# Kernel optimization log

Hardware: AMD Instinct MI355X
Metric: run time of the kernel (lower is better)

## Reference

```python
"""Hybrid bidirectional encoder trunk (one layer), applied with shared weights to two request batches.

Layer:  u = RMSNorm(x)
        z = u @ w_in   (one combined projection; columns split into
                        attention q|k|v for 3 dilated head groups, RG-LRU x-branch, RG-LRU gate branch,
                        attention merge gate, recurrent merge gate)
        A = dilated sliding-window attention (groups (128,1),(512,4),(2048,16); T5 relative bias;
            groups combined per head slot by their softmax denominators) -> @ w_attn_o (D_MODEL)
        R = centred width-4 depthwise conv -> bidirectional RG-LRU (separate gate/decay params per
            direction, directions summed) * gelu(gate branch) -> @ w_rnn_o (D_MODEL)
        x = x + (sigmoid(g_A) * A + sigmoid(g_R) * R) @ w_out
        x = x + squared-ReLU MLP(RMSNorm(x))
 final RMSNorm.
Inputs : x_prompt (BATCH, SEQ, D_MODEL), x_sample (DEC_BATCH, DEC_SEQ, D_MODEL), weights.
Outputs: (y_prompt (BATCH, SEQ, D_MODEL), y_sample (DEC_BATCH, DEC_SEQ, D_MODEL)).
"""
import math
import jax, jax.numpy as jnp
from jax import lax

D_MODEL = 2048
BATCH = 16
SEQ = 2048
DEPTH = 1
DEC_BATCH = 4
DEC_SEQ = 4096

HEAD_DIM = 128
HEADS_PER_GROUP = 4
DILATED_GROUPS = ((128, 1), (512, 4), (2048, 16))
N_GROUPS = len(DILATED_GROUPS)
N_ATTN_HEADS = N_GROUPS * HEADS_PER_GROUP
ATTN_W = N_ATTN_HEADS * HEAD_DIM
ATTN_OUT_W = HEADS_PER_GROUP * HEAD_DIM
NUM_BUCKETS = 32
REL_MAX_DIST = 1024
LRU_W = 1536
LRU_BLOCKS = 12
LRU_BLOCK_W = LRU_W // LRU_BLOCKS
LRU_C = 8.0
CONV_W = 4
D_FF = 4 * D_MODEL
NORM_EPS = 1e-6
NEG_INF = -1e30
D_IN = 3 * ATTN_W + 2 * LRU_W + 2 * D_MODEL
SPLIT_POINTS = (ATTN_W, 2 * ATTN_W, 3 * ATTN_W, 3 * ATTN_W + LRU_W,
                3 * ATTN_W + 2 * LRU_W, 3 * ATTN_W + 2 * LRU_W + D_MODEL)


def _rmsnorm(x, g):
    xf = x.astype(jnp.float32)
    y = xf * lax.rsqrt(jnp.mean(xf * xf, axis=-1, keepdims=True) + NORM_EPS)
    return (y * g.astype(jnp.float32)).astype(x.dtype)


def _t5_bucket(rel):
    """Bidirectional T5 bucket of signed token distance rel = key_pos - query_pos (int32)."""
    half = NUM_BUCKETS // 2
    max_exact = half // 2
    n = jnp.abs(rel)
    nf = jnp.maximum(n, 1).astype(jnp.float32)
    large = max_exact + (jnp.log(nf / max_exact) / math.log(REL_MAX_DIST / max_exact)
                         * (half - max_exact)).astype(jnp.int32)
    large = jnp.minimum(large, half - 1)
    return jnp.where(rel > 0, half, 0) + jnp.where(n < max_exact, n, large)


def _dilated_group(q, k, v, bias_tab, window, dil):
    """q,k,v: (B, S, H, hd); bias_tab: (NUM_BUCKETS, H).
    Each query attends to positions at offsets j*dil, |j| <= window/(2*dil).
    Returns normalised output (B, S, H, hd) f32 and log-denominator (B, S, H) f32."""
    B, S, H, hd = q.shape
    L = S // dil
    C = window // (2 * dil)
    N = B * dil

    def fold(t):
        return t.reshape(B, L, dil, H, hd).transpose(0, 2, 1, 3, 4).reshape(N, L, H, hd)

    q, k, v = fold(q), fold(k), fold(v)
    nb = -(-L // C)
    Lp = nb * C
    qb = jnp.pad(q, ((0, 0), (0, Lp - L), (0, 0), (0, 0))).reshape(N, nb, C, H, hd)

    def band(t):
        tp = jnp.pad(t, ((0, 0), (C, Lp - L + C), (0, 0), (0, 0))).reshape(N, nb + 2, C, H, hd)
        return jnp.concatenate([tp[:, :-2], tp[:, 1:-1], tp[:, 2:]], axis=2)

    kb, vb = band(k), band(v)
    s = jnp.einsum('nbqhd,nbkhd->nbhqk', qb, kb).astype(jnp.float32) * (HEAD_DIM ** -0.5)
    qi = jnp.arange(C, dtype=jnp.int32)[:, None]
    ki = jnp.arange(3 * C, dtype=jnp.int32)[None, :] - C
    rel = ki - qi
    key_idx = jnp.arange(nb, dtype=jnp.int32)[:, None, None] * C + ki[None]
    valid = (jnp.abs(rel) <= C)[None] & (key_idx >= 0) & (key_idx < L)
    bias = bias_tab.astype(jnp.float32)[_t5_bucket(rel * dil)].transpose(2, 0, 1)
    s = jnp.where(valid[None, :, None], s + bias[None, None], NEG_INF)
    m = jnp.max(s, axis=-1)
    p = jnp.exp(s - m[..., None])
    l = jnp.sum(p, axis=-1)
    o = jnp.einsum('nbhqk,nbkhd->nbqhd', p, vb.astype(jnp.float32))
    o = o / l.transpose(0, 1, 3, 2)[..., None]
    lse = (m + jnp.log(l)).transpose(0, 1, 3, 2)
    o = o.reshape(N, Lp, H, hd)[:, :L]
    lse = lse.reshape(N, Lp, H)[:, :L]
    o = o.reshape(B, dil, L, H, hd).transpose(0, 2, 1, 3, 4).reshape(B, S, H, hd)
    lse = lse.reshape(B, dil, L, H).transpose(0, 2, 1, 3).reshape(B, S, H)
    return o, lse


def _centred_conv(x, w, b):
    """Depthwise conv over sequence, taps at offsets -2..+1. x: (B,S,W), w: (CONV_W, W)."""
    S = x.shape[1]
    left = CONV_W // 2
    xp = jnp.pad(x, ((0, 0), (left, CONV_W - 1 - left), (0, 0)))
    y = b
    for t in range(CONV_W):
        y = y + xp[:, t:t + S] * w[t]
    return y


def _block_diag(x, w, b):
    B, S, _ = x.shape
    xb = x.reshape(B, S, LRU_BLOCKS, LRU_BLOCK_W)
    return jnp.einsum('bsni,nij->bsnj', xb, w.astype(jnp.float32)).reshape(B, S, LRU_W) + b.astype(jnp.float32)


def _lin_combine(e1, e2):
    a1, b1 = e1
    a2, b2 = e2
    return a1 * a2, a2 * b1 + b2


def _rglru(x, wa, ba, wx, bx, lam):
    """Forward-direction RG-LRU over axis 1. x: (B,S,LRU_W) f32."""
    r = jax.nn.sigmoid(_block_diag(x, wa, ba))
    i = jax.nn.sigmoid(_block_diag(x, wx, bx))
    log_a = -LRU_C * r * jax.nn.softplus(-lam.astype(jnp.float32))
    a = jnp.exp(log_a)
    u = jnp.sqrt(-jnp.expm1(2.0 * log_a)) * (i * x)
    _, h = lax.associative_scan(_lin_combine, (a, u), axis=1)
    return h


def _mixer(u, rel_bias, w_in, conv_w, conv_b, lru_wa, lru_ba, lru_wx, lru_bx, lru_lambda,
           w_attn_o, w_rnn_o, w_out):
    B, S, _ = u.shape
    z = u @ w_in
    q, k, v, rx, ry, g_attn, g_rnn = jnp.split(z, SPLIT_POINTS, axis=-1)
    q = q.reshape(B, S, N_ATTN_HEADS, HEAD_DIM)
    k = k.reshape(B, S, N_ATTN_HEADS, HEAD_DIM)
    v = v.reshape(B, S, N_ATTN_HEADS, HEAD_DIM)
    outs, lses = [], []
    for g, (window, dil) in enumerate(DILATED_GROUPS):
        hs = slice(g * HEADS_PER_GROUP, (g + 1) * HEADS_PER_GROUP)
        o, lse = _dilated_group(q[:, :, hs], k[:, :, hs], v[:, :, hs], rel_bias[:, hs], window, dil)
        outs.append(o)
        lses.append(lse)
    wts = jax.nn.softmax(jnp.stack(lses), axis=0)
    attn = jnp.sum(wts[..., None] * jnp.stack(outs), axis=0).reshape(B, S, ATTN_OUT_W).astype(u.dtype)

    xc = _centred_conv(rx.astype(jnp.float32), conv_w.astype(jnp.float32), conv_b.astype(jnp.float32))
    h_fwd = _rglru(xc, lru_wa[0], lru_ba[0], lru_wx[0], lru_bx[0], lru_lambda[0])
    h_bwd = jnp.flip(_rglru(jnp.flip(xc, axis=1), lru_wa[1], lru_ba[1], lru_wx[1], lru_bx[1],
                            lru_lambda[1]), axis=1)
    rnn = ((h_fwd + h_bwd) * jax.nn.gelu(ry.astype(jnp.float32))).astype(u.dtype)

    merged = jax.nn.sigmoid(g_attn) * (attn @ w_attn_o) + jax.nn.sigmoid(g_rnn) * (rnn @ w_rnn_o)
    return merged @ w_out


def _mlp(u, w1, w2):
    return jnp.square(jax.nn.relu(u @ w1)) @ w2


def setup_inputs(seed: int = 0) -> dict:
    key = jax.random.key(seed)
    ks = jax.random.split(key, 24)
    f32 = jnp.float32
    nrm = lambda k, shape, scale: jax.random.normal(k, shape, f32) * scale
    u = jax.random.uniform(ks[12], (DEPTH, 2, LRU_W), f32, minval=0.9, maxval=0.999)
    a0 = u ** (1.0 / LRU_C)
    lru_lambda = jnp.log(a0) - jnp.log1p(-a0)
    return {
        "x_prompt": nrm(ks[0], (BATCH, SEQ, D_MODEL), 1.0),
        "x_sample": nrm(ks[1], (DEC_BATCH, DEC_SEQ, D_MODEL), 1.0),
        "rel_bias": nrm(ks[2], (NUM_BUCKETS, N_ATTN_HEADS), 0.5),
        "norm_mix_g": 1.0 + nrm(ks[3], (DEPTH, D_MODEL), 0.05),
        "w_in": nrm(ks[4], (DEPTH, D_MODEL, D_IN), D_MODEL ** -0.5),
        "conv_w": nrm(ks[5], (DEPTH, CONV_W, LRU_W), 0.5),
        "conv_b": nrm(ks[6], (DEPTH, LRU_W), 0.05),
        "lru_wa": nrm(ks[7], (DEPTH, 2, LRU_BLOCKS, LRU_BLOCK_W, LRU_BLOCK_W), LRU_BLOCK_W ** -0.5),
        "lru_ba": nrm(ks[8], (DEPTH, 2, LRU_W), 0.1),
        "lru_wx": nrm(ks[9], (DEPTH, 2, LRU_BLOCKS, LRU_BLOCK_W, LRU_BLOCK_W), LRU_BLOCK_W ** -0.5),
        "lru_bx": nrm(ks[10], (DEPTH, 2, LRU_W), 0.1),
        "lru_lambda": lru_lambda,
        "w_attn_o": nrm(ks[13], (DEPTH, ATTN_OUT_W, D_MODEL), ATTN_OUT_W ** -0.5),
        "w_rnn_o": nrm(ks[14], (DEPTH, LRU_W, D_MODEL), LRU_W ** -0.5),
        "w_out": nrm(ks[15], (DEPTH, D_MODEL, D_MODEL), D_MODEL ** -0.5),
        "norm_mlp_g": 1.0 + nrm(ks[16], (DEPTH, D_MODEL), 0.05),
        "w_mlp_in": nrm(ks[17], (DEPTH, D_MODEL, D_FF), D_MODEL ** -0.5),
        "w_mlp_out": nrm(ks[18], (DEPTH, D_FF, D_MODEL), D_FF ** -0.5),
        "norm_final_g": 1.0 + nrm(ks[19], (D_MODEL,), 0.05),
    }


def reference(x_prompt, x_sample, rel_bias, norm_mix_g, w_in, conv_w, conv_b, lru_wa, lru_ba,
              lru_wx, lru_bx, lru_lambda, w_attn_o, w_rnn_o, w_out, norm_mlp_g, w_mlp_in,
              w_mlp_out, norm_final_g):
    def trunk(x):
        for l in range(DEPTH):
            x = x + _mixer(_rmsnorm(x, norm_mix_g[l]), rel_bias, w_in[l], conv_w[l], conv_b[l],
                           lru_wa[l], lru_ba[l], lru_wx[l], lru_bx[l], lru_lambda[l],
                           w_attn_o[l], w_rnn_o[l], w_out[l])
            x = x + _mlp(_rmsnorm(x, norm_mlp_g[l]), w_mlp_in[l], w_mlp_out[l])
        return _rmsnorm(x, norm_final_g)

    y_prompt = trunk(x_prompt)
    y_sample = trunk(x_sample)
    return (y_prompt, y_sample)
```

## Files before the change

### kernel.hip

```cpp
#include <hip/hip_runtime.h>
#include <hip/hip_cooperative_groups.h>
#include <cstdio>
#include <cstdint>
namespace cg = cooperative_groups;

#ifndef MK_MULTI
#define MK_MULTI 0
#endif

constexpr int DM = 2048, CH = 16384, NCH = 3;
constexpr int DIN = 11776;
constexpr int C_Q = 0, C_K = 1536, C_V = 3072, C_RX = 4608, C_RY = 6144, C_GA = 7680, C_GR = 9728;
constexpr int DFF = 8192, AW = 512, LW = 1536;
constexpr float NORM_EPS = 1e-6f;
constexpr float LOG2E = 1.4426950408889634f;
constexpr float QSCALE = 0.08838834764831845f * 1.4426950408889634f;

namespace pg8 {
#define PG8_LAS __attribute__((address_space(3)))
typedef unsigned short bf16_t;
typedef short bf16x8 __attribute__((ext_vector_type(8)));
typedef float f32x4 __attribute__((ext_vector_type(4)));
typedef unsigned u32x4 __attribute__((ext_vector_type(4)));
constexpr int BM = 256, BK = 64, HALF = 128, HTB = HALF * BK * 2  , STAGE_BYTES = 8 * HTB, NXCD = 8, WGM = 8;
// ... 136 lines not shown
#define PG8_BAR __builtin_amdgcn_s_barrier()
#define PG8_SCHED __builtin_amdgcn_sched_barrier(0)
    Unit cur, nxt; int ui = 0;
    if (!S.next(0, cur)) return;
    f32x4 acc[2][2][4][2];
#pragma unroll
    for (int a = 0; a < 2; ++a)
#pragma unroll
        for (int b = 0; b < 2; ++b)
#pragma unroll
            for (int m = 0; m < 4; ++m)
#pragma unroll
                for (int n = 0; n < 2; ++n) acc[a][b][m][n] = (f32x4){0.f, 0.f, 0.f, 0.f};
    bf16x8 At[4][2], B0[2][2], B1[2][2];
    const char* cA = (const char*)g.A + (size_t)cur.pm * tstep; const char* cB = (const char*)g.Bt + (size_t)cur.pn * tstep;
    S.a_ready(cur);
    if constexpr (SP2) {
        PG8_STAGE(PG8_SB(0, 0), cB, voffB); PG8_STAGE(PG8_SB(0, 1), cB + hstep, voffB); PG8_STAGE(PG8_SA(0, 0), cA, voffA); PG8_STAGE(PG8_SA(0, 1), cA + hstep, voffA);
        if (wr == 1) PG8_BAR;
        PG8_WAIT_V(2); PG8_BAR;
        PG8_STAGE(PG8_SB(1, 0), cB + kstep, voffB); PG8_STAGE(PG8_SA(1, 0), cA + kstep, voffA); PG8_STAGE(PG8_SB(1, 1), cB + hstep + kstep, voffB);
        PG8_WAIT_V(6); PG8_BAR;
    } else {
        PG8_STAGE(PG8_SB(0, 0), cB, voffB); PG8_STAGE(PG8_SA(0, 0), cA, voffA); PG8_STAGE(PG8_SB(0, 1), cB + hstep, voffB); PG8_STAGE(PG8_SA(0, 1), cA + hstep, voffA);
        if (wr == 1) PG8_BAR;
        PG8_WAIT_V(4); PG8_BAR;
        PG8_STAGE(PG8_SB(1, 0), cB + kstep, voffB); PG8_STAGE(PG8_SA(1, 0), cA + kstep, voffA); PG8_STAGE(PG8_SB(1, 1), cB + hstep + kstep, voffB);
        PG8_WAIT_V(6); PG8_BAR;
    }
    for (;;) {
        const bool has_next = S.next(ui + 1, nxt);
        const char* nA = has_next ? (const char*)g.A + (size_t)nxt.pm * tstep : cA; const char* nB = has_next ? (const char*)g.Bt + (size_t)nxt.pn * tstep : cB;
        for (int t = 0; t < nt; t += 2) {
            const bool last = (t == nt - 2);
            const char* a1 = cA + (size_t)(t + 1) * kstep;
            const char* a2 = last ? nA : cA + (size_t)(t + 2) * kstep; const char* b2 = last ? nB : cB + (size_t)(t + 2) * kstep;
            const char* a3 = a2 + kstep; const char* b3 = b2 + kstep;
            if (last && has_next) S.a_ready(nxt);
            if constexpr (SP2) {
            PG8_LDB(B0, 0, 0); PG8_LDB(B1, 0, 1); PG8_SCHED; PG8_LDA(At, 0, 0); PG8_STAGE(PG8_SA(1, 1), a1 + hstep, voffA);
            PG8_WAIT_V(8); PG8_WAIT_L(0); PG8_BAR; PG8_MMA(0, 0, At, B0); PG8_MMA(0, 1, At, B1); PG8_BAR; PG8_SCHED;
            PG8_LDA(At, 0, 1); PG8_STAGE(PG8_SB(0, 0), b2, voffB); PG8_STAGE(PG8_SB(0, 1), b2 + hstep, voffB); PG8_STAGE(PG8_SA(0, 0), a2, voffA);
            PG8_WAIT_V(8); PG8_WAIT_L(0); PG8_BAR; PG8_MMA(1, 0, At, B0); PG8_MMA(1, 1, At, B1); PG8_BAR; PG8_SCHED;
            PG8_LDB(B0, 1, 0); PG8_LDB(B1, 1, 1); PG8_SCHED; PG8_LDA(At, 1, 0); PG8_STAGE(PG8_SA(0, 1), a2 + hstep, voffA);
            PG8_WAIT_V(8); PG8_WAIT_L(0); PG8_BAR; PG8_MMA(0, 0, At, B0); PG8_MMA(0, 1, At, B1); PG8_BAR; PG8_SCHED;
            PG8_LDA(At, 1, 1); PG8_STAGE(PG8_SB(1, 0), b3, voffB); PG8_STAGE(PG8_SB(1, 1), b3 + hstep, voffB); PG8_STAGE(PG8_SA(1, 0), a3, voffA);
            PG8_WAIT_V(8); PG8_WAIT_L(0); PG8_BAR; PG8_MMA(1, 0, At, B0); PG8_MMA(1, 1, At, B1); PG8_BAR; PG8_SCHED;
            } else {
            PG8_LDB(B0, 0, 0); PG8_SCHED; PG8_LDA(At, 0, 0); PG8_STAGE(PG8_SA(1, 1), a1 + hstep, voffA);
            PG8_WAIT_L(8); PG8_BAR; PG8_WAIT_L(0); PG8_MMA(0, 0, At, B0); PG8_BAR; PG8_SCHED;
            PG8_LDB(B1, 0, 1); PG8_STAGE(PG8_SB(0, 0), b2, voffB);
            PG8_BAR; PG8_WAIT_L(0); PG8_MMA(0, 1, At, B1); PG8_BAR;
            PG8_LDA(At, 0, 1); PG8_STAGE(PG8_SA(0, 0), a2, voffA);
            PG8_BAR; PG8_WAIT_L(0); PG8_MMA(1, 0, At, B0); PG8_BAR; PG8_SCHED;
            PG8_STAGE(PG8_SB(0, 1), b2 + hstep, voffB);
            PG8_WAIT_V(6); PG8_BAR; PG8_MMA(1, 1, At, B1); PG8_BAR;
            PG8_LDB(B0, 1, 0); PG8_SCHED; PG8_LDA(At, 1, 0); PG8_STAGE(PG8_SA(0, 1), a2 + hstep, voffA);
            PG8_WAIT_L(8); PG8_BAR; PG8_WAIT_L(0); PG8_MMA(0, 0, At, B0); PG8_BAR; PG8_SCHED;
            PG8_LDB(B1, 1, 1); PG8_STAGE(PG8_SB(1, 0), b3, voffB);
            PG8_BAR; PG8_WAIT_L(0); PG8_MMA(0, 1, At, B1); PG8_BAR;
            PG8_LDA(At, 1, 1); PG8_STAGE(PG8_SA(1, 0), a3, voffA);
            PG8_BAR; PG8_WAIT_L(0); PG8_MMA(1, 0, At, B0); PG8_BAR; PG8_SCHED;
            PG8_STAGE(PG8_SB(1, 1), b3 + hstep, voffB);
            PG8_WAIT_V(6); PG8_BAR; PG8_MMA(1, 1, At, B1); PG8_BAR;
            }
        }
        if constexpr (ALIGN_EPI) { if (wr == 0) PG8_BAR; }
        if constexpr (!Epi::AFTER_DRAIN) { E(acc, cur, wr, wc, fr, fq); S.done(cur); }
        if (!has_next) break;
#pragma unroll
        for (int a = 0; a < 2; ++a)
#pragma unroll
            for (int b = 0; b < 2; ++b)
#pragma unroll
                for (int m = 0; m < 4; ++m)
#pragma unroll
                    for (int n = 0; n < 2; ++n) acc[a][b][m][n] = (f32x4){0.f, 0.f, 0.f, 0.f};
        cur = nxt; cA = nA; cB = nB; ++ui;
        if constexpr (ALIGN_EPI) { if (wr == 1) PG8_BAR; }
    }
    PG8_WAIT_V(0);
    if constexpr (!ALIGN_EPI) { if (wr == 0) PG8_BAR; }
    PG8_BAR;
    if constexpr (Epi::AFTER_DRAIN) { E.fused(acc, cur, wr, wc, fr, fq, lds, wid, lane); S.done(cur); }
#undef PG8_SA
#undef PG8_SB
#undef PG8_STAGE
#undef PG8_LDA
#undef PG8_LDB
#undef PG8_MMA
#undef PG8_WAIT_V
#undef PG8_WAIT_L
#undef PG8_BAR
#undef PG8_SCHED
}
}

constexpr size_t MiB = (size_t)1 << 20;
constexpr size_t WS_CTL = 0;
constexpr size_t WS_WIN = 1 * MiB;
constexpr size_t WS_WAO = 47 * MiB;
constexpr size_t WS_WRO = 49 * MiB;
constexpr size_t WS_WOUT = 55 * MiB;
constexpr size_t WS_W1 = 63 * MiB;
constexpr size_t WS_W2 = 95 * MiB;
constexpr size_t WS_WL = 127 * MiB;
constexpr size_t WS_SS = 129 * MiB;
constexpr size_t WS_LSUM = 131 * MiB;
constexpr size_t WS_LCAR = 137 * MiB;
constexpr size_t WS_LSE = 140 * MiB;
constexpr size_t WS_XN = 141 * MiB;
constexpr size_t WS_ATT = 205 * MiB;
constexpr size_t WS_RNN = 221 * MiB;
constexpr size_t WS_OG = 269 * MiB;
constexpr size_t WS_MG = 317 * MiB;
constexpr size_t WS_MG1 = 381 * MiB;
constexpr size_t WS_Z = 509 * MiB;
constexpr size_t WS_END = 877 * MiB;

constexpr int LDS_BYTES = 131072 + 1024;
constexpr int NPH = 9;
constexpr int NPHASES = 1 + NCH * NPH;

#define LAS __attribute__((address_space(3)))
typedef unsigned short bf16_t;
typedef short bf16x8 __attribute__((ext_vector_type(8)));
typedef short s16x4 __attribute__((ext_vector_type(4)));
typedef float f32x4 __attribute__((ext_vector_type(4)));
typedef unsigned u32x4 __attribute__((ext_vector_type(4)));
typedef unsigned u32x2 __attribute__((ext_vector_type(2)));
#define LDS_WAIT() asm volatile("s_waitcnt lgkmcnt(0)" ::: "memory")

__device__ __forceinline__ unsigned pk2(float lo, float hi) { return pg8::cvt_pk_bf16(lo, hi); }
__device__ __forceinline__ float bflo(unsigned w) { return __uint_as_float(w << 16); }
__device__ __forceinline__ float bfhi(unsigned w) { return __uint_as_float(w & 0xffff0000u); }
__device__ __forceinline__ float wave_sum(float v) {
#pragma unroll
    for (int o = 1; o < 64; o <<= 1) v += __shfl_xor(v, o);
    return v;
}
__device__ __forceinline__ float fast_sigmoid(float x) { return __builtin_amdgcn_rcpf(1.0f + __builtin_amdgcn_exp2f(-LOG2E * x)); }
__device__ __forceinline__ unsigned off_b(unsigned row, unsigned ch) { return 256u * row + 16u * (ch ^ (((row & 3u) << 2) | ((row >> 2) & 3u))); }
__device__ __forceinline__ s16x4 ldtr(LAS const unsigned char* p) { return __builtin_bit_cast(s16x4, __builtin_amdgcn_ds_read_tr16_b64_v4i16((LAS s16x4*)p)); }
template <int CTRL> __device__ __forceinline__ float dpp_f(float old, float v) {
    return __int_as_float(__builtin_amdgcn_update_dpp(__float_as_int(old), __float_as_int(v), CTRL, 0xf, 0xf, false));
}

struct Args { const float* in[19]; float* out; unsigned char* ws; int ph_lo, ph_hi; };
__device__ __forceinline__ unsigned long long ldsptr(LAS unsigned char* lds, int i) {
    const LAS unsigned* p = (const LAS unsigned*)(lds + 131072 + 8 * i);
    const unsigned lo = __builtin_amdgcn_readfirstlane(p[0]), hi = __builtin_amdgcn_readfirstlane(p[1]);
    return ((unsigned long long)hi << 32) | lo;
}
#define ARGP(i) ((const float*)ldsptr(lds, (i)))

__device__ __forceinline__ void transpose_item(const float* W, int K, int N, bf16_t* WT, const float* ksc, LAS float* scr, int item, int lane) {
    const int nblk = N / 32, kb = item / nblk, nb = item % nblk, k0 = 64 * kb, n0 = 32 * nb;
#pragma unroll 8
    for (int i = 0; i < 32; ++i) { const int kk = 2 * i + (lane >> 5); float v = W[(size_t)(k0 + kk) * N + n0 + (lane & 31)]; if (ksc) v *= ksc[k0 + kk]; scr[kk * 33 + (lane & 31)] = v; }
    LDS_WAIT(); asm volatile("" ::: "memory");
    const int c = lane & 7;
#pragma unroll
    for (int j = 0; j < 4; ++j) { const int n = (lane >> 3) + 8 * j; const LAS float* s = scr + (8 * c) * 33 + n;
        u32x4 o; o.x = pk2(s[0 * 33], s[1 * 33]); o.y = pk2(s[2 * 33], s[3 * 33]); o.z = pk2(s[4 * 33], s[5 * 33]); o.w = pk2(s[6 * 33], s[7 * 33]);
        *(u32x4*)(WT + (size_t)(n0 + n) * K + k0 + 8 * c) = o; }
    LDS_WAIT(); asm volatile("" ::: "memory");
}
__device__ __forceinline__ void phase_weights(LAS unsigned char* lds, unsigned char* ws, int gw, int NGW, int wave, int lane) {
    LAS float* scr = (LAS float*)(lds + wave * 16384);
    constexpr int I_IN = (DM / 64) * (DIN / 32), I_AO = (AW / 64) * (DM / 32), I_RO = (LW / 64) * (DM / 32), I_OUT = (DM / 64) * (DM / 32),
                  I_1 = (DM / 64) * (DFF / 32), I_2 = (DFF / 64) * (DM / 32), I_L = 48 * 8;
    constexpr int NITEMS = I_IN + I_AO + I_RO + I_OUT + I_1 + I_2 + I_L;
    for (int it = gw; it < NITEMS; it += NGW) {
        int r = it;
        if (r < I_IN) { transpose_item(ARGP(4), DM, DIN, (bf16_t*)(ws + WS_WIN), nullptr, scr, r, lane); continue; } r -= I_IN;
        if (r < I_AO) { transpose_item(ARGP(12), AW, DM, (bf16_t*)(ws + WS_WAO), nullptr, scr, r, lane); continue; } r -= I_AO;
        if (r < I_RO) { transpose_item(ARGP(13), LW, DM, (bf16_t*)(ws + WS_WRO), nullptr, scr, r, lane); continue; } r -= I_RO;
        if (r < I_OUT) { transpose_item(ARGP(14), DM, DM, (bf16_t*)(ws + WS_WOUT), nullptr, scr, r, lane); continue; } r -= I_OUT;
        if (r < I_1) { transpose_item(ARGP(16), DM, DFF, (bf16_t*)(ws + WS_W1), ARGP(15), scr, r, lane); continue; } r -= I_1;
        if (r < I_2) { transpose_item(ARGP(17), DFF, DM, (bf16_t*)(ws + WS_W2), nullptr, scr, r, lane); continue; } r -= I_2;
        {
            const int mi = r >> 3, sub = r & 7, q = mi / 12, n = mi % 12, dir = q >> 1, type = q & 1;
            const float* src = (type ? ARGP(9) : ARGP(7)) + (size_t)(dir * 12 + n) * 128 * 128;
            transpose_item(src, 128, 128, (bf16_t*)(ws + WS_WL) + (size_t)(n * 4 + q) * 128 * 128, nullptr, scr, sub, lane);
        }
    }
}
__device__ __forceinline__ void phase_xnorm(const float* x, const float* gain, bf16_t* XN, int gw, int NGW, int lane) {
    for (int m = gw; m < CH; m += NGW) {
        const f32x4* xr = (const f32x4*)(x + (size_t)m * DM) + lane;
        f32x4 v[8]; float s = 0.f;
#pragma unroll
        for (int j = 0; j < 8; ++j) { v[j] = xr[64 * j]; s += (v[j][0] * v[j][0] + v[j][1] * v[j][1]) + (v[j][2] * v[j][2] + v[j][3] * v[j][3]); }
        const float rstd = 1.0f / sqrtf(wave_sum(s) * (1.0f / DM) + NORM_EPS);
        u32x2* o = (u32x2*)(XN + (size_t)m * DM) + lane;
#pragma unroll
        for (int j = 0; j < 8; ++j) { const f32x4 g = ((const f32x4*)gain)[64 * j + lane]; const f32x4 y = v[j] * rstd * g;
            u32x2 w; w.x = pk2(y[0], y[1]); w.y = pk2(y[2], y[3]); o[64 * j] = w; }
    }
}
__device__ __forceinline__ void phase_final_norm(float* out, const float* SS, const float* gain, int gw, int NGW, int lane) {
    for (int m = gw; m < CH; m += NGW) {
        const float p = lane < 32 ? SS[(size_t)m * 32 + lane] : 0.f;
        const float rstd = 1.0f / sqrtf(wave_sum(p) * (1.0f / DM) + NORM_EPS);
        f32x4* xr = (f32x4*)(out + (size_t)m * DM) + lane;
#pragma unroll
        for (int j = 0; j < 8; ++j) { const f32x4 g = ((const f32x4*)gain)[64 * j + lane]; xr[64 * j] = xr[64 * j] * rstd * g; }
    }
}

__device__ __forceinline__ void phase_attn(LAS unsigned char* lds, const bf16_t* Z, const float* rel_bias, bf16_t* OG, float* LSE, int S, int tid, int lane, int wave, int G) {
    LAS float* tab = (LAS float*)lds;
    for (int e = tid; e < 12 * 192; e += 512) {
        const int hh = e / 192, ri = e % 192, rel = ri - 95, gg = hh >> 2, dist = rel * (1 << (2 * gg));
        const int n = dist < 0 ? -dist : dist; const float nf = (float)(n < 1 ? 1 : n);
        int large = 8 + (int)(logf(nf / 8.0f) / logf(128.0f) * 8.0f); large = large < 15 ? large : 15;
        const int bucket = (dist > 0 ? 16 : 0) + (n < 8 ? n : large);
        tab[e] = (rel >= -64 && rel <= 64) ? rel_bias[bucket * 12 + hh] * LOG2E : -1e30f;
    }
    __syncthreads();
    const int gw = blockIdx.x * 8 + wave, NGW = G * 8;
    const int c = lane & 15, g4 = lane >> 4, tq = c >> 2, tp = c & 3;
    LAS unsigned char* vt = lds + 16384 + wave * 8192;
    constexpr int PER_GRP = CH / 8;
    for (int item = gw; item < 3 * PER_GRP; item += NGW) {
        const int grp = item / PER_GRP; int idx = item % PER_GRP;
        const int sh = 2 * grp, L = S >> sh, nqb = L >> 5;
        const int qb = idx % nqb; idx /= nqb; const int h = idx & 3; idx >>= 2; const int r = idx & ((1 << sh) - 1); const int b = idx >> sh;
        const int head = grp * 4 + h, i0 = qb * 32;
        const size_t rowbase = (size_t)b * S + r;
        const bf16_t* Zq = Z + C_Q + head * 128; const bf16_t* Zk = Z + C_K + head * 128; const bf16_t* Zv = Z + C_V + head * 128;
        bf16x8 qf[2][4];
#pragma unroll
        for (int qt = 0; qt < 2; ++qt)
#pragma unroll
            for (int s = 0; s < 4; ++s) qf[qt][s] = *(const bf16x8*)(Zq + (rowbase + ((size_t)(i0 + 16 * qt + c) << sh)) * DIN + 32 * s + 8 * g4);
        f32x4 sa[2][10];
        bf16x8 kf[4];
        { int fi = i0 - 64 + c; fi = fi < 0 ? 0 : (fi > L - 1 ? L - 1 : fi);
          const bf16_t* kp = Zk + (rowbase + ((size_t)fi << sh)) * DIN + 8 * g4;
#pragma unroll
          for (int s = 0; s < 4; ++s) kf[s] = *(const bf16x8*)(kp + 32 * s); }
#pragma unroll
        for (int kt = 0; kt < 10; ++kt) {
            bf16x8 kn[4];
            if (kt + 1 < 10) { int fi = i0 - 64 + 16 * (kt + 1) + c; fi = fi < 0 ? 0 : (fi > L - 1 ? L - 1 : fi);
                const bf16_t* kp = Zk + (rowbase + ((size_t)fi << sh)) * DIN + 8 * g4;
#pragma unroll
                for (int s = 0; s < 4; ++s) kn[s] = *(const bf16x8*)(kp + 32 * s); }
#pragma unroll
            for (int qt = 0; qt < 2; ++qt) { f32x4 acc = (f32x4){0.f, 0.f, 0.f, 0.f};
#pragma unroll
                for (int s = 0; s < 4; ++s) acc = __builtin_amdgcn_mfma_f32_16x16x32_bf16(kf[s], qf[qt][s], acc, 0, 0, 0);
                sa[qt][kt] = acc; }
            if (kt + 1 < 10) {
#pragma unroll
                for (int s = 0; s < 4; ++s) kf[s] = kn[s]; }
            __builtin_amdgcn_sched_barrier(0);
        }
        const LAS float* tb = tab + head * 192 + 95 - 64 - c;
        const bool edge = (i0 < 64) || (i0 + 96 > L);
        float mx[2], ls[2];
#pragma unroll
        for (int qt = 0; qt < 2; ++qt) {
            float m = -1e30f;
#pragma unroll
            for (int kt = 0; kt < 10; ++kt) {
                const f32x4 bv = *(const LAS f32x4*)(tb + 16 * kt + 4 * g4 - 16 * qt);
                sa[qt][kt] = sa[qt][kt] + bv; }
            if (edge) {
#pragma unroll
                for (int kt = 0; kt < 10; ++kt)
#pragma unroll
                    for (int j = 0; j < 4; ++j) { const int fi = i0 - 64 + 16 * kt + 4 * g4 + j; if (fi < 0 || fi >= L) sa[qt][kt][j] = -1e30f; }
            }
#pragma unroll
            for (int kt = 0; kt < 10; ++kt) m = fmaxf(fmaxf(m, fmaxf(sa[qt][kt][0], sa[qt][kt][1])), fmaxf(sa[qt][kt][2], sa[qt][kt][3]));
            m = fmaxf(m, __shfl_xor(m, 16)); m = fmaxf(m, __shfl_xor(m, 32)); mx[qt] = m;
            float sum = 0.f;
#pragma unroll
            for (int kt = 0; kt < 10; ++kt)
#pragma unroll
                for (int j = 0; j < 4; ++j) { const float p = __builtin_amdgcn_exp2f(sa[qt][kt][j] - m); sa[qt][kt][j] = p; sum += p; }
            sum += __shfl_xor(sum, 16); sum += __shfl_xor(sum, 32); ls[qt] = sum;
            __builtin_amdgcn_sched_barrier(0);
        }
        bf16x8 pf[2][5];
#pragma unroll
        for (int qt = 0; qt < 2; ++qt)
#pragma unroll
            for (int ks = 0; ks < 5; ++ks) { const f32x4 p0 = sa[qt][2 * ks], p1 = sa[qt][2 * ks + 1];
                u32x4 w; w.x = pk2(p0[0], p0[1]); w.y = pk2(p0[2], p0[3]); w.z = pk2(p1[0], p1[1]); w.w = pk2(p1[2], p1[3]);
                pf[qt][ks] = __builtin_bit_cast(bf16x8, w); }
        f32x4 oa[2][8];
#pragma unroll
        for (int qt = 0; qt < 2; ++qt)
#pragma unroll
            for (int cc = 0; cc < 8; ++cc) oa[qt][cc] = (f32x4){0.f, 0.f, 0.f, 0.f};
        u32x4 vr[8];
#pragma unroll
        for (int i = 0; i < 8; ++i) { int fi = i0 - 64 + g4 + 4 * i; fi = fi < 0 ? 0 : (fi > L - 1 ? L - 1 : fi);
            vr[i] = *(const u32x4*)(Zv + (rowbase + ((size_t)fi << sh)) * DIN + 8 * c); }
#pragma unroll
        for (int ks = 0; ks < 5; ++ks) {
#pragma unroll
            for (int i = 0; i < 8; ++i) *(LAS u32x4*)(vt + off_b(g4 + 4 * i, c)) = vr[i];
            if (ks + 1 < 5) {
#pragma unroll
                for (int i = 0; i < 8; ++i) { int fi = i0 - 64 + 32 * (ks + 1) + g4 + 4 * i; fi = fi < 0 ? 0 : (fi > L - 1 ? L - 1 : fi);
                    vr[i] = *(const u32x4*)(Zv + (rowbase + ((size_t)fi << sh)) * DIN + 8 * c); } }
#pragma unroll
            for (int cc = 0; cc < 8; ++cc) {
                const s16x4 lo = ldtr(vt + off_b(4 * g4 + tq, 2 * cc + (tp >> 1)) + 8 * (tp & 1));
                const s16x4 hi = ldtr(vt + off_b(16 + 4 * g4 + tq, 2 * cc + (tp >> 1)) + 8 * (tp & 1));
                const bf16x8 vf = (bf16x8){lo[0], lo[1], lo[2], lo[3], hi[0], hi[1], hi[2], hi[3]};
#pragma unroll
                for (int qt = 0; qt < 2; ++qt) oa[qt][cc] = __builtin_amdgcn_mfma_f32_16x16x32_bf16(vf, pf[qt][ks], oa[qt][cc], 0, 0, 0);
            }
            __builtin_amdgcn_sched_barrier(0);
        }
#pragma unroll
        for (int qt = 0; qt < 2; ++qt) {
            const float inv = 1.0f / ls[qt];
            const size_t row = rowbase + ((size_t)(i0 + 16 * qt + c) << sh);
            bf16_t* op = OG + ((size_t)grp * CH + row) * AW + h * 128 + 4 * g4;
#pragma unroll
            for (int cc = 0; cc < 8; ++cc) { const f32x4 o = oa[qt][cc] * inv; u32x2 w; w.x = pk2(o[0], o[1]); w.y = pk2(o[2], o[3]); *(u32x2*)(op + 16 * cc) = w; }
            if (g4 == 0) LSE[((size_t)grp * CH + row) * 4 + h] = mx[qt] + log2f(ls[qt]);
        }
    }
}
__device__ __forceinline__ void phase_combine(const bf16_t* OG, const float* LSE, bf16_t* ATT, int tid, int G) {
    for (size_t idx = (size_t)blockIdx.x * 512 + tid; idx < (size_t)CH * 64; idx += (size_t)G * 512) {
        const size_t row = idx >> 6; const int ck = (int)(idx & 63), h = ck >> 4;
        const float l0 = LSE[(row) * 4 + h], l1 = LSE[((size_t)CH + row) * 4 + h], l2 = LSE[((size_t)2 * CH + row) * 4 + h];
        const float M = fmaxf(l0, fmaxf(l1, l2));
        float w0 = __builtin_amdgcn_exp2f(l0 - M), w1 = __builtin_amdgcn_exp2f(l1 - M), w2 = __builtin_amdgcn_exp2f(l2 - M);
        const float inv = 1.0f / (w0 + w1 + w2); w0 *= inv; w1 *= inv; w2 *= inv;
        const u32x4 a = *(const u32x4*)(OG + row * AW + ck * 8), b = *(const u32x4*)(OG + ((size_t)CH + row) * AW + ck * 8), d = *(const u32x4*)(OG + ((size_t)2 * CH + row) * AW + ck * 8);
        u32x4 o;
#pragma unroll
        for (int e = 0; e < 4; ++e) { const float lo = w0 * bflo(a[e]) + w1 * bflo(b[e]) + w2 * bflo(d[e]), hi = w0 * bfhi(a[e]) + w1 * bfhi(b[e]) + w2 * bfhi(d[e]); o[e] = pk2(lo, hi); }
        *(u32x4*)(ATT + row * AW + ck * 8) = o;
    }
}

constexpr int LRU_RAW = 0, LRU_RAWP = 272, LRU_XC = 18432;
template <int PASS> __device__ __forceinline__ void phase_lru(LAS unsigned char* lds, const bf16_t* Z, const bf16_t* WL, float* LSUM, const float* LCAR, bf16_t* RNN,
                                                              int S, int tid, int lane, int wave, int G) {
    const int c = lane & 15, g4 = lane >> 4;
    const float* conv_w = ARGP(5); const float* conv_b = ARGP(6); const float* lba = ARGP(8); const float* lbx = ARGP(10); const float* lam = ARGP(11);
    for (int item = blockIdx.x; item < 12 * 64; item += G) {
        const int n = item >> 6, run = item & 63;
        const int ch0 = n * 128 + wave * 16 + 4 * g4;
        bf16x8 wf[4][4];
#pragma unroll
        for (int q = 0; q < 4; ++q)
#pragma unroll
            for (int s = 0; s < 4; ++s) wf[q][s] = *(const bf16x8*)(WL + ((size_t)((n * 4 + q) * 128 + wave * 16 + c)) * 128 + 32 * s + 8 * g4);
        f32x4 cw[4], cb, bav[2], bxv[2], sp2[2];
#pragma unroll
        for (int k = 0; k < 4; ++k) cw[k] = *(const f32x4*)(conv_w + k * LW + ch0);
        cb = *(const f32x4*)(conv_b + ch0);
#pragma unroll
        for (int d = 0; d < 2; ++d) { bav[d] = *(const f32x4*)(lba + d * LW + ch0); bxv[d] = *(const f32x4*)(lbx + d * LW + ch0);
            const f32x4 lv = *(const f32x4*)(lam + d * LW + ch0);
#pragma unroll
            for (int j = 0; j < 4; ++j) sp2[d][j] = 8.0f * LOG2E * log1pf(expf(-lv[j])); }
        for (int sg = 0; sg < 4; ++sg) {
            const int seg = run * 4 + sg, t0 = seg * 64, spos = t0 & (S - 1);
            for (int idx = tid; idx < 67 * 16; idx += 512) { const int rr = idx >> 4, chk = idx & 15, sp_ = spos - 2 + rr;
                u32x4 v = (u32x4){0u, 0u, 0u, 0u};
                if (sp_ >= 0 && sp_ < S) v = *(const u32x4*)(Z + (size_t)(t0 - 2 + rr) * DIN + C_RX + n * 128 + 8 * chk);
                *(LAS u32x4*)(lds + LRU_RAW + rr * LRU_RAWP + 16 * chk) = v; }
            __syncthreads();
            f32x4 xc[4];
#pragma unroll
            for (int t = 0; t < 4; ++t) { f32x4 acc = cb;
#pragma unroll
                for (int k = 0; k < 4; ++k) { const u32x2 rw = *(const LAS u32x2*)(lds + LRU_RAW + (16 * t + c + k) * LRU_RAWP + (wave * 16 + 4 * g4) * 2);
                    acc = acc + (f32x4){bflo(rw.x), bfhi(rw.x), bflo(rw.y), bfhi(rw.y)} * cw[k]; }
                xc[t] = acc;
                u32x2 w; w.x = pk2(acc[0], acc[1]); w.y = pk2(acc[2], acc[3]);
                *(LAS u32x2*)(lds + LRU_XC + off_b(16 * t + c, 2 * wave + (g4 >> 1)) + 8 * (g4 & 1)) = w; }
            __syncthreads();
            f32x4 hf[4];
            {
                f32x4 Hc = (f32x4){0.f, 0.f, 0.f, 0.f}, Ac = (f32x4){1.f, 1.f, 1.f, 1.f};
                if (PASS == 1) Hc = *(const f32x4*)(LCAR + (size_t)(seg * 2 + 0) * LW + ch0);
#pragma unroll
                for (int t = 0; t < 4; ++t) {
                    f32x4 gr = (f32x4){0.f, 0.f, 0.f, 0.f}, gi = gr;
#pragma unroll
                    for (int s = 0; s < 4; ++s) { const bf16x8 bfr = *(const LAS bf16x8*)(lds + LRU_XC + off_b(16 * t + c, 4 * s + g4));
                        gr = __builtin_amdgcn_mfma_f32_16x16x32_bf16(wf[0][s], bfr, gr, 0, 0, 0); gi = __builtin_amdgcn_mfma_f32_16x16x32_bf16(wf[1][s], bfr, gi, 0, 0, 0); }
#pragma unroll
                    for (int j = 0; j < 4; ++j) {
                        const float rg = fast_sigmoid(gr[j] + bav[0][j]), ig = fast_sigmoid(gi[j] + bxv[0][j]);
                        float av = __builtin_amdgcn_exp2f(-rg * sp2[0][j]);
                        float hv = sqrtf(fmaxf(1.0f - av * av, 0.f)) * (ig * xc[t][j]);
#define LRU_STEP_F(sft) { const float ap = dpp_f<0x110 + sft>(1.0f, av), hp = dpp_f<0x110 + sft>(0.0f, hv); hv = fmaf(av, hp, hv); av = av * ap; }
                        LRU_STEP_F(1) LRU_STEP_F(2) LRU_STEP_F(4) LRU_STEP_F(8)
#undef LRU_STEP_F
                        const float hfull = fmaf(av, Hc[j], hv);
                        if (PASS == 1) hf[t][j] = hfull;
                        Hc[j] = __shfl(hfull, (lane & 48) | 15);
                        if (PASS == 0) Ac[j] *= __shfl(av, (lane & 48) | 15);
                    }
                    __builtin_amdgcn_sched_barrier(0);
                }
                if (PASS == 0 && c == 0) {
#pragma unroll
                    for (int j = 0; j < 4; ++j) { float* sp = LSUM + ((size_t)(seg * 2 + 0) * LW + ch0 + j) * 2; sp[0] = Ac[j]; sp[1] = Hc[j]; }
                }
            }
            {
                f32x4 Hc = (f32x4){0.f, 0.f, 0.f, 0.f}, Ac = (f32x4){1.f, 1.f, 1.f, 1.f};
                if (PASS == 1) Hc = *(const f32x4*)(LCAR + (size_t)(seg * 2 + 1) * LW + ch0);
#pragma unroll
                for (int tt = 0; tt < 4; ++tt) { const int t = 3 - tt;
                    f32x4 gr = (f32x4){0.f, 0.f, 0.f, 0.f}, gi = gr;
#pragma unroll
                    for (int s = 0; s < 4; ++s) { const bf16x8 bfr = *(const LAS bf16x8*)(lds + LRU_XC + off_b(16 * t + c, 4 * s + g4));
                        gr = __builtin_amdgcn_mfma_f32_16x16x32_bf16(wf[2][s], bfr, gr, 0, 0, 0); gi = __builtin_amdgcn_mfma_f32_16x16x32_bf16(wf[3][s], bfr, gi, 0, 0, 0); }
                    u32x2 ryw = (u32x2){0u, 0u};
                    if (PASS == 1) ryw = *(const u32x2*)(Z + (size_t)(t0 + 16 * t + c) * DIN + C_RY + ch0);
                    f32x4 ov;
#pragma unroll
                    for (int j = 0; j < 4; ++j) {
                        const float rg = fast_sigmoid(gr[j] + bav[1][j]), ig = fast_sigmoid(gi[j] + bxv[1][j]);
                        float av = __builtin_amdgcn_exp2f(-rg * sp2[1][j]);
                        float hv = sqrtf(fmaxf(1.0f - av * av, 0.f)) * (ig * xc[t][j]);
#define LRU_STEP_B(sft) { const float ap = dpp_f<0x100 + sft>(1.0f, av), hp = dpp_f<0x100 + sft>(0.0f, hv); hv = fmaf(av, hp, hv); av = av * ap; }
                        LRU_STEP_B(1) LRU_STEP_B(2) LRU_STEP_B(4) LRU_STEP_B(8)
#undef LRU_STEP_B
                        const float hfull = fmaf(av, Hc[j], hv);
                        Hc[j] = __shfl(hfull, lane & 48);
                        if (PASS == 0) Ac[j] *= __shfl(av, lane & 48);
                        if (PASS == 1) { const float y = (j & 1) ? bfhi(j < 2 ? ryw.x : ryw.y) : bflo(j < 2 ? ryw.x : ryw.y);
                            const float ge = y * __builtin_amdgcn_rcpf(1.0f + __builtin_amdgcn_exp2f(-2.3022082f * (y + 0.044715f * y * y * y)));
                            ov[j] = (hf[t][j] + hfull) * ge; }
                    }
                    if (PASS == 1) { u32x2 w; w.x = pk2(ov[0], ov[1]); w.y = pk2(ov[2], ov[3]); *(u32x2*)(RNN + (size_t)(t0 + 16 * t + c) * LW + ch0) = w; }
                    __builtin_amdgcn_sched_barrier(0);
                }
                if (PASS == 0 && c == 0) {
#pragma unroll
                    for (int j = 0; j < 4; ++j) { float* sp = LSUM + ((size_t)(seg * 2 + 1) * LW + ch0 + j) * 2; sp[0] = Ac[j]; sp[1] = Hc[j]; }
                }
            }
            __syncthreads();
        }
    }
}
__device__ __forceinline__ void phase_lru_carry(const float* LSUM, float* LCAR, int S, int tid, int G) {
    const int nseq = CH / S, nseg = S / 64;
    for (int idx = blockIdx.x * 512 + tid; idx < nseq * 2 * LW; idx += G * 512) {
        const int ch = idx % LW, dir = (idx / LW) & 1, b = idx / (2 * LW);
        float H = 0.f;
        for (int i = 0; i < nseg; ++i) { const int s = dir ? nseg - 1 - i : i, seg = b * nseg + s;
            const size_t o = (size_t)(seg * 2 + dir) * LW + ch;
            LCAR[o] = H; const float A = LSUM[o * 2], h = LSUM[o * 2 + 1]; H = fmaf(A, H, h); }
    }
}

#ifndef ONLY_K
#define EN(k) true
#else
#define EN(k) ((k) == ONLY_K)
#endif
__global__ void __launch_bounds__(512, 2) fwd_kernel(Args args) {
    extern __shared__ __attribute__((aligned(16))) unsigned char lds_raw[];
    LAS unsigned char* lds = (LAS unsigned char*)lds_raw;
    {
        LAS unsigned long long* pt = (LAS unsigned long long*)(lds + 131072);
        if (threadIdx.x == 0) {
#pragma unroll
            for (int i = 0; i < 19; ++i) pt[i] = (unsigned long long)args.in[i];
            pt[19] = (unsigned long long)args.out; pt[20] = (unsigned long long)args.ws;
        }
        __syncthreads();
    }
    cg::grid_group grid = cg::this_grid();

    const int ph_hi = args.ph_hi;
    for (int p = args.ph_lo; p < ph_hi; ++p) {
        int tid = threadIdx.x; asm volatile("" : "+v"(tid));
        const int lane = tid & 63, wave = __builtin_amdgcn_readfirstlane(tid >> 6);
        const int G = gridDim.x, gw = blockIdx.x * 8 + wave, NGW = G * 8;
        unsigned char* ws = (unsigned char*)ldsptr(lds, 20);
        bf16_t* const WIN = (bf16_t*)(ws + WS_WIN); bf16_t* const WAO = (bf16_t*)(ws + WS_WAO); bf16_t* const WRO = (bf16_t*)(ws + WS_WRO); bf16_t* const WOUT = (bf16_t*)(ws + WS_WOUT);
        bf16_t* const W1 = (bf16_t*)(ws + WS_W1); bf16_t* const W2 = (bf16_t*)(ws + WS_W2); bf16_t* const WL = (bf16_t*)(ws + WS_WL);
        float* const SS = (float*)(ws + WS_SS); float* const LSUM = (float*)(ws + WS_LSUM); float* const LCAR = (float*)(ws + WS_LCAR); float* const LSE = (float*)(ws + WS_LSE);
        bf16_t* const XN = (bf16_t*)(ws + WS_XN); bf16_t* const ATT = (bf16_t*)(ws + WS_ATT); bf16_t* const RNN = (bf16_t*)(ws + WS_RNN); bf16_t* const OG = (bf16_t*)(ws + WS_OG);
        bf16_t* const MG = (bf16_t*)(ws + WS_MG); float* const MG1 = (float*)(ws + WS_MG1); bf16_t* const Z = (bf16_t*)(ws + WS_Z); bf16_t* const HB = (bf16_t*)(ws + WS_Z);
        if (EN(9) && p == 0) {
            phase_weights(lds, ws, gw, NGW, wave, lane);
            phase_xnorm(ARGP(0), ARGP(3), XN, gw, NGW, lane);
        } else {
            const int ck = (p - 1) / NPH, k = (p - 1) % NPH;
            const int S = ck < 2 ? 2048 : 4096;
            const float* xin = ck < 2 ? ARGP(0) + (size_t)ck * CH * DM : ARGP(1);
            float* out = (float*)ARGP(19) + (size_t)ck * CH * DM;
            if (EN(0) && k == 0) {
                pg8::Gemm g{XN, WIN, CH, DIN, DM}; pg8::StaticOrder So; So.init(CH, DIN, G, (int)blockIdx.x);
                pg8::EpiZ E{Z};
                pg8::gemm_phase<pg8::EpiZ, pg8::StaticOrder, true, true>(lds, g, So, E);
            } else if (EN(1) && k == 1) {
#ifndef NO_LRU0
                phase_lru<0>(lds, Z, WL, LSUM, LCAR, RNN, S, tid, lane, wave, G);
                __syncthreads();
#endif
#ifndef NO_ATTN
                phase_attn(lds, Z, ARGP(2), OG, LSE, S, tid, lane, wave, G);
#endif
            } else if (EN(2) && k == 2) {
                phase_lru_carry(LSUM, LCAR, S, tid, G);
                phase_combine(OG, LSE, ATT, tid, G);
            } else if (EN(3) && k == 3) {
                phase_lru<1>(lds, Z, WL, LSUM, LCAR, RNN, S, tid, lane, wave, G);
            } else if (EN(4) && k == 4) {
                { pg8::Gemm g{ATT, WAO, CH, DM, AW}; pg8::StaticOrder So; So.init(CH, DM, G, (int)blockIdx.x);
                  pg8::EpiGate<false> E{Z + C_GA, MG1, MG};
                  pg8::gemm_phase<pg8::EpiGate<false>, pg8::StaticOrder, true, true>(lds, g, So, E); }
                { pg8::Gemm g{RNN, WRO, CH, DM, LW}; pg8::StaticOrder So; So.init(CH, DM, G, (int)blockIdx.x);
                  pg8::EpiGate<true> E{Z + C_GR, MG1, MG};
                  pg8::gemm_phase<pg8::EpiGate<true>, pg8::StaticOrder, true, true>(lds, g, So, E); }
            } else if (EN(5) && k == 5) {
                pg8::Gemm g{MG, WOUT, CH, DM, DM}; pg8::StaticOrder So; So.init(CH, DM, G, (int)blockIdx.x);
                pg8::EpiRes<true> E{xin, out, XN, SS};
                pg8::gemm_phase<pg8::EpiRes<true>, pg8::StaticOrder, true, true>(lds, g, So, E);
            } else if (EN(6) && k == 6) {
                pg8::Gemm g{XN, W1, CH, DFF, DM}; pg8::StaticOrder So; So.init(CH, DFF, G, (int)blockIdx.x);
                pg8::EpiMlpUp E{SS, HB};
                pg8::gemm_phase<pg8::EpiMlpUp, pg8::StaticOrder, true, true>(lds, g, So, E);
            } else if (EN(7) && k == 7) {
                pg8::Gemm g{HB, W2, CH, DM, DFF}; pg8::StaticOrder So; So.init(CH, DM, G, (int)blockIdx.x);
                pg8::EpiRes<false> E{out, out, XN, SS};
                pg8::gemm_phase<pg8::EpiRes<false>, pg8::StaticOrder, true, true>(lds, g, So, E);
            } else if (EN(8)) {
                phase_final_norm(out, SS, ARGP(18), gw, NGW, lane);
                if (ck + 1 < NCH) { const float* xn = (ck + 1) < 2 ? ARGP(0) + (size_t)(ck + 1) * CH * DM : ARGP(1); phase_xnorm(xn, ARGP(3), XN, gw, NGW, lane); }
            }
        }
        if (p + 1 < ph_hi) { __syncthreads(); grid.sync(); }
    }
}

extern "C" void kernel_launch(void* const* d_in, const int* in_sizes, int n_in, void* d_out, int out_size, void* d_ws, size_t ws_size, hipStream_t stream) {
    static int grid = 0;
    if (grid == 0) {
        if (n_in != 19 || ws_size < WS_END) { fprintf(stderr, "kernel_launch: unexpected n_in %d / ws_size %zu\n", n_in, ws_size); grid = -1; return; }
        int dev = 0, cus = 0, per_cu = 0;
        hipGetDevice(&dev); hipDeviceGetAttribute(&cus, hipDeviceAttributeMultiprocessorCount, dev);
        if (hipFuncSetAttribute((const void*)fwd_kernel, hipFuncAttributeMaxDynamicSharedMemorySize, LDS_BYTES) != hipSuccess) { fprintf(stderr, "kernel_launch: hipFuncSetAttribute failed\n"); grid = -1; return; }
        hipOccupancyMaxActiveBlocksPerMultiprocessor(&per_cu, (const void*)fwd_kernel, 512, LDS_BYTES);
        (void)hipGetLastError();
        if (per_cu < 1) fprintf(stderr, "kernel_launch: occupancy query says %d blocks per CU\n", per_cu);
        grid = cus > 0 ? cus : 256;
    }
    if (grid < 0) return;
    Args a{};
    for (int i = 0; i < 19; ++i) a.in[i] = (const float*)d_in[i];
    a.out = (float*)d_out; a.ws = (unsigned char*)d_ws;
#if MK_MULTI
    for (int p = 0; p < NPHASES; ++p) { a.ph_lo = p; a.ph_hi = p + 1; hipLaunchKernelGGL(fwd_kernel, dim3(grid), dim3(512), LDS_BYTES, stream, a); }
#else
    a.ph_lo = 0; a.ph_hi = NPHASES;
    void* kargs[] = {&a};
    hipError_t e = hipLaunchCooperativeKernel((const void*)fwd_kernel, dim3(grid), dim3(512), kargs, LDS_BYTES, stream);
    if (e != hipSuccess) fprintf(stderr, "kernel_launch: cooperative launch failed: %s (grid %d)\n", hipGetErrorString(e), grid);
#endif
}
```

Measured before the change: 8.627 ms.

## Prefetch next LRU segment into registers and move per-channel constants to LDS

The RG-LRU phase now loads the next 64-token segment's conv input into registers while the current segment's scan runs, instead of loading it synchronously at the top of each segment. The RY gate values and the carry values are hoisted ahead of the scan. Per-channel bias and decay constants are moved from registers into LDS to relieve register pressure. Pointers are tagged as global address space and sqrt uses the hardware builtin. A REP_MASK debug option for repeating phases is added but is off by default. The trade-offs are extra LDS reads per step and more live registers for the prefetch buffer.

After: 8.294 ms. 1.04x faster.

```diff
diff --git a/kernel.hip b/kernel.hip
--- a/kernel.hip
+++ b/kernel.hip
@@ -312,7 +312,8 @@
     const unsigned lo = __builtin_amdgcn_readfirstlane(p[0]), hi = __builtin_amdgcn_readfirstlane(p[1]);
     return ((unsigned long long)hi << 32) | lo;
 }
-#define ARGP(i) ((const float*)ldsptr(lds, (i)))
+#define GAS __attribute__((address_space(1)))
+#define ARGP(i) ((const float*)(GAS const float*)ldsptr(lds, (i)))
 
 __device__ __forceinline__ void transpose_item(const float* W, int K, int N, bf16_t* WT, const float* ksc, LAS float* scr, int item, int lane) {
     const int nblk = N / 32, kb = item / nblk, nb = item % nblk, k0 = 64 * kb, n0 = 32 * nb;
@@ -505,7 +506,7 @@
     }
 }
 
-constexpr int LRU_RAW = 0, LRU_RAWP = 272, LRU_XC = 18432;
+constexpr int LRU_RAW = 0, LRU_RAWP = 272, LRU_XC = 18432, LRU_KC = 36864;
 template <int PASS> __device__ __forceinline__ void phase_lru(LAS unsigned char* lds, const bf16_t* Z, const bf16_t* WL, float* LSUM, const float* LCAR, bf16_t* RNN,
                                                               int S, int tid, int lane, int wave, int G) {
     const int c = lane & 15, g4 = lane >> 4;
@@ -518,21 +519,33 @@
         for (int q = 0; q < 4; ++q)
 #pragma unroll
             for (int s = 0; s < 4; ++s) wf[q][s] = *(const bf16x8*)(WL + ((size_t)((n * 4 + q) * 128 + wave * 16 + c)) * 128 + 32 * s + 8 * g4);
-        f32x4 cw[4], cb, bav[2], bxv[2], sp2[2];
-#pragma unroll
-        for (int k = 0; k < 4; ++k) cw[k] = *(const f32x4*)(conv_w + k * LW + ch0);
-        cb = *(const f32x4*)(conv_b + ch0);
-#pragma unroll
-        for (int d = 0; d < 2; ++d) { bav[d] = *(const f32x4*)(lba + d * LW + ch0); bxv[d] = *(const f32x4*)(lbx + d * LW + ch0);
-            const f32x4 lv = *(const f32x4*)(lam + d * LW + ch0);
-#pragma unroll
-            for (int j = 0; j < 4; ++j) sp2[d][j] = 8.0f * LOG2E * log1pf(expf(-lv[j])); }
+        LAS f32x4* kc = (LAS f32x4*)(lds + LRU_KC + wave * 6144);
+#pragma unroll
+        for (int d = 0; d < 2; ++d) { kc[(3 * d + 0) * 64 + lane] = *(const f32x4*)(lba + d * LW + ch0); kc[(3 * d + 1) * 64 + lane] = *(const f32x4*)(lbx + d * LW + ch0);
+            const f32x4 lv = *(const f32x4*)(lam + d * LW + ch0); f32x4 sp;
+#pragma unroll
+            for (int j = 0; j < 4; ++j) sp[j] = 8.0f * LOG2E * log1pf(expf(-lv[j]));
+            kc[(3 * d + 2) * 64 + lane] = sp; }
+        u32x4 rawr[3];
+#define LRU_LOAD_RAW(SEG) { const int t0_ = (SEG) * 64, spos_ = t0_ & (S - 1); \
+            _Pragma("unroll") for (int i = 0; i < 3; ++i) { const int idx = tid + 512 * i, rr = idx >> 4, chk = idx & 15, sp_ = spos_ - 2 + rr; \
+                rawr[i] = (u32x4){0u, 0u, 0u, 0u}; \
+                if (idx < 67 * 16 && sp_ >= 0 && sp_ < S) rawr[i] = *(const u32x4*)(Z + (size_t)(t0_ - 2 + rr) * DIN + C_RX + n * 128 + 8 * chk); } }
+        LRU_LOAD_RAW(run * 4)
         for (int sg = 0; sg < 4; ++sg) {
-            const int seg = run * 4 + sg, t0 = seg * 64, spos = t0 & (S - 1);
-            for (int idx = tid; idx < 67 * 16; idx += 512) { const int rr = idx >> 4, chk = idx & 15, sp_ = spos - 2 + rr;
-                u32x4 v = (u32x4){0u, 0u, 0u, 0u};
-                if (sp_ >= 0 && sp_ < S) v = *(const u32x4*)(Z + (size_t)(t0 - 2 + rr) * DIN + C_RX + n * 128 + 8 * chk);
-                *(LAS u32x4*)(lds + LRU_RAW + rr * LRU_RAWP + 16 * chk) = v; }
+            const int seg = run * 4 + sg, t0 = seg * 64;
+#pragma unroll
+            for (int i = 0; i < 3; ++i) { const int idx = tid + 512 * i; if (idx < 67 * 16) *(LAS u32x4*)(lds + LRU_RAW + (idx >> 4) * LRU_RAWP + 16 * (idx & 15)) = rawr[i]; }
+            u32x2 ryr[4]; f32x4 car[2];
+            if (PASS == 1) {
+#pragma unroll
+                for (int t = 0; t < 4; ++t) ryr[t] = *(const u32x2*)(Z + (size_t)(t0 + 16 * t + c) * DIN + C_RY + ch0);
+                car[0] = *(const f32x4*)(LCAR + (size_t)(seg * 2 + 0) * LW + ch0); car[1] = *(const f32x4*)(LCAR + (size_t)(seg * 2 + 1) * LW + ch0);
+            }
+            f32x4 cw[4], cb;
+#pragma unroll
+            for (int k = 0; k < 4; ++k) cw[k] = *(const f32x4*)(conv_w + k * LW + ch0);
+            cb = *(const f32x4*)(conv_b + ch0);
             __syncthreads();
             f32x4 xc[4];
 #pragma unroll
@@ -544,21 +557,23 @@
                 u32x2 w; w.x = pk2(acc[0], acc[1]); w.y = pk2(acc[2], acc[3]);
                 *(LAS u32x2*)(lds + LRU_XC + off_b(16 * t + c, 2 * wave + (g4 >> 1)) + 8 * (g4 & 1)) = w; }
             __syncthreads();
+            if (sg + 1 < 4) LRU_LOAD_RAW(seg + 1)
             f32x4 hf[4];
             {
                 f32x4 Hc = (f32x4){0.f, 0.f, 0.f, 0.f}, Ac = (f32x4){1.f, 1.f, 1.f, 1.f};
-                if (PASS == 1) Hc = *(const f32x4*)(LCAR + (size_t)(seg * 2 + 0) * LW + ch0);
+                if (PASS == 1) Hc = car[0];
 #pragma unroll
                 for (int t = 0; t < 4; ++t) {
                     f32x4 gr = (f32x4){0.f, 0.f, 0.f, 0.f}, gi = gr;
 #pragma unroll
                     for (int s = 0; s < 4; ++s) { const bf16x8 bfr = *(const LAS bf16x8*)(lds + LRU_XC + off_b(16 * t + c, 4 * s + g4));
                         gr = __builtin_amdgcn_mfma_f32_16x16x32_bf16(wf[0][s], bfr, gr, 0, 0, 0); gi = __builtin_amdgcn_mfma_f32_16x16x32_bf16(wf[1][s], bfr, gi, 0, 0, 0); }
+                    const f32x4 kba = kc[0 * 64 + lane], kbx = kc[1 * 64 + lane], ksp = kc[2 * 64 + lane];
 #pragma unroll
                     for (int j = 0; j < 4; ++j) {
-                        const float rg = fast_sigmoid(gr[j] + bav[0][j]), ig = fast_sigmoid(gi[j] + bxv[0][j]);
-                        float av = __builtin_amdgcn_exp2f(-rg * sp2[0][j]);
-                        float hv = sqrtf(fmaxf(1.0f - av * av, 0.f)) * (ig * xc[t][j]);
+                        const float rg = fast_sigmoid(gr[j] + kba[j]), ig = fast_sigmoid(gi[j] + kbx[j]);
+                        float av = __builtin_amdgcn_exp2f(-rg * ksp[j]);
+                        float hv = __builtin_amdgcn_sqrtf(fmaxf(1.0f - av * av, 0.f)) * (ig * xc[t][j]);
 #define LRU_STEP_F(sft) { const float ap = dpp_f<0x110 + sft>(1.0f, av), hp = dpp_f<0x110 + sft>(0.0f, hv); hv = fmaf(av, hp, hv); av = av * ap; }
                         LRU_STEP_F(1) LRU_STEP_F(2) LRU_STEP_F(4) LRU_STEP_F(8)
 #undef LRU_STEP_F
@@ -576,28 +591,27 @@
             }
             {
                 f32x4 Hc = (f32x4){0.f, 0.f, 0.f, 0.f}, Ac = (f32x4){1.f, 1.f, 1.f, 1.f};
-                if (PASS == 1) Hc = *(const f32x4*)(LCAR + (size_t)(seg * 2 + 1) * LW + ch0);
+                if (PASS == 1) Hc = car[1];
 #pragma unroll
                 for (int tt = 0; tt < 4; ++tt) { const int t = 3 - tt;
                     f32x4 gr = (f32x4){0.f, 0.f, 0.f, 0.f}, gi = gr;
 #pragma unroll
                     for (int s = 0; s < 4; ++s) { const bf16x8 bfr = *(const LAS bf16x8*)(lds + LRU_XC + off_b(16 * t + c, 4 * s + g4));
                         gr = __builtin_amdgcn_mfma_f32_16x16x32_bf16(wf[2][s], bfr, gr, 0, 0, 0); gi = __builtin_amdgcn_mfma_f32_16x16x32_bf16(wf[3][s], bfr, gi, 0, 0, 0); }
-                    u32x2 ryw = (u32x2){0u, 0u};
-                    if (PASS == 1) ryw = *(const u32x2*)(Z + (size_t)(t0 + 16 * t + c) * DIN + C_RY + ch0);
                     f32x4 ov;
+                    const f32x4 kba = kc[3 * 64 + lane], kbx = kc[4 * 64 + lane], ksp = kc[5 * 64 + lane];
 #pragma unroll
                     for (int j = 0; j < 4; ++j) {
-                        const float rg = fast_sigmoid(gr[j] + bav[1][j]), ig = fast_sigmoid(gi[j] + bxv[1][j]);
-                        float av = __builtin_amdgcn_exp2f(-rg * sp2[1][j]);
-                        float hv = sqrtf(fmaxf(1.0f - av * av, 0.f)) * (ig * xc[t][j]);
+                        const float rg = fast_sigmoid(gr[j] + kba[j]), ig = fast_sigmoid(gi[j] + kbx[j]);
+                        float av = __builtin_amdgcn_exp2f(-rg * ksp[j]);
+                        float hv = __builtin_amdgcn_sqrtf(fmaxf(1.0f - av * av, 0.f)) * (ig * xc[t][j]);
 #define LRU_STEP_B(sft) { const float ap = dpp_f<0x100 + sft>(1.0f, av), hp = dpp_f<0x100 + sft>(0.0f, hv); hv = fmaf(av, hp, hv); av = av * ap; }
                         LRU_STEP_B(1) LRU_STEP_B(2) LRU_STEP_B(4) LRU_STEP_B(8)
 #undef LRU_STEP_B
                         const float hfull = fmaf(av, Hc[j], hv);
                         Hc[j] = __shfl(hfull, lane & 48);
                         if (PASS == 0) Ac[j] *= __shfl(av, lane & 48);
-                        if (PASS == 1) { const float y = (j & 1) ? bfhi(j < 2 ? ryw.x : ryw.y) : bflo(j < 2 ? ryw.x : ryw.y);
+                        if (PASS == 1) { const unsigned rw = j < 2 ? ryr[t].x : ryr[t].y; const float y = (j & 1) ? bfhi(rw) : bflo(rw);
                             const float ge = y * __builtin_amdgcn_rcpf(1.0f + __builtin_amdgcn_exp2f(-2.3022082f * (y + 0.044715f * y * y * y)));
                             ov[j] = (hf[t][j] + hfull) * ge; }
                     }
@@ -609,8 +623,9 @@
                     for (int j = 0; j < 4; ++j) { float* sp = LSUM + ((size_t)(seg * 2 + 1) * LW + ch0 + j) * 2; sp[0] = Ac[j]; sp[1] = Hc[j]; }
                 }
             }
-            __syncthreads();
-        }
+        }
+#undef LRU_LOAD_RAW
+        __syncthreads();
     }
 }
 __device__ __forceinline__ void phase_lru_carry(const float* LSUM, float* LCAR, int S, int tid, int G) {
@@ -624,6 +639,9 @@
     }
 }
 
+#ifndef REP_MASK
+#define REP_MASK 0
+#endif
 #ifndef ONLY_K
 #define EN(k) true
 #else
@@ -644,11 +662,14 @@
     cg::grid_group grid = cg::this_grid();
 
     const int ph_hi = args.ph_hi;
-    for (int p = args.ph_lo; p < ph_hi; ++p) {
+    for (int q = 2 * args.ph_lo; q < 2 * ph_hi; ++q) {
+        const int p = q >> 1;
+        if (REP_MASK == 0 && (q & 1)) continue;
+        if (REP_MASK != 0 && (q & 1) && !((REP_MASK >> (p == 0 ? 9 : (p - 1) % NPH)) & 1)) { if (p + 1 < ph_hi) { __syncthreads(); grid.sync(); } continue; }
         int tid = threadIdx.x; asm volatile("" : "+v"(tid));
         const int lane = tid & 63, wave = __builtin_amdgcn_readfirstlane(tid >> 6);
         const int G = gridDim.x, gw = blockIdx.x * 8 + wave, NGW = G * 8;
-        unsigned char* ws = (unsigned char*)ldsptr(lds, 20);
+        unsigned char* ws = (unsigned char*)(GAS unsigned char*)ldsptr(lds, 20);
         bf16_t* const WIN = (bf16_t*)(ws + WS_WIN); bf16_t* const WAO = (bf16_t*)(ws + WS_WAO); bf16_t* const WRO = (bf16_t*)(ws + WS_WRO); bf16_t* const WOUT = (bf16_t*)(ws + WS_WOUT);
         bf16_t* const W1 = (bf16_t*)(ws + WS_W1); bf16_t* const W2 = (bf16_t*)(ws + WS_W2); bf16_t* const WL = (bf16_t*)(ws + WS_WL);
         float* const SS = (float*)(ws + WS_SS); float* const LSUM = (float*)(ws + WS_LSUM); float* const LCAR = (float*)(ws + WS_LCAR); float* const LSE = (float*)(ws + WS_LSE);
@@ -703,6 +724,7 @@
                 if (ck + 1 < NCH) { const float* xn = (ck + 1) < 2 ? ARGP(0) + (size_t)(ck + 1) * CH * DM : ARGP(1); phase_xnorm(xn, ARGP(3), XN, gw, NGW, lane); }
             }
         }
+        if (REP_MASK != 0 && !(q & 1)) continue;
         if (p + 1 < ph_hi) { __syncthreads(); grid.sync(); }
     }
 }
```
